# Optimization experiments

Measured on AMD Instinct MI355X. Metric: run time of the kernel, lower is better.

Reference implementation:

```python
"""Bidirectional hybrid encoder trunk: DEPTH interleaved pre-norm residual layers.

Layer i uses token mixer (i mod 3): 0 = 2-D neighbourhood attention over the
token grid, 1 = short gated depthwise convolution mixer, 2 = grouped-query
attention with qk-RMSNorm and 2-D axial rotary positions. Every layer is then
followed by a gated MLP with a centred depthwise convolution between the
up-projection and the activation. A final RMSNorm closes the trunk.

Inputs: x (BATCH, SEQ, D_MODEL) float32 plus per-layer / per-mixer parameters
stacked on a leading layer axis. Output: (BATCH, SEQ, D_MODEL).
"""
import jax, jax.numpy as jnp
from jax import lax

D_MODEL = 2048
BATCH = 8
SEQ = 2048
DEPTH = 4

N_MIXERS = 3
GRID_W = 64
HEAD_DIM = 128
EPS = 1e-6
NEG_INF = -1e30
NA_HEADS = D_MODEL // HEAD_DIM
NA_WIN_R = 8
NA_WIN_C = 16
SC_WIDTH = 3
GQA_Q_HEADS = D_MODEL // HEAD_DIM
GQA_KV_HEADS = GQA_Q_HEADS // 4
GQA_GROUP = GQA_Q_HEADS // GQA_KV_HEADS
Q_BLOCK = 128
ROPE_THETA = 10000.0
D_FF = ((8 * D_MODEL // 3 + 255) // 256) * 256
FFN_CONV_WIDTH = 3


def rms_norm(x, g):
    xf = x.astype(jnp.float32)
    y = xf * lax.rsqrt(jnp.mean(xf * xf, axis=-1, keepdims=True) + EPS)
    return (y * g.astype(jnp.float32)).astype(x.dtype)


def dwconv_centered(x, w):
    """Centred depthwise conv over positions, zero padded. x (B,S,C), w (K,C)."""
    k = w.shape[0]
    pad = k // 2
    s = x.shape[1]
    xp = jnp.pad(x, ((0, 0), (pad, k - 1 - pad), (0, 0)))
    out = xp[:, 0:s] * w[0]
    for i in range(1, k):
        out = out + xp[:, i:i + s] * w[i]
    return out


def neighborhood_attention(x, w_qkv, rpb, w_o):
    """2-D neighbourhood attention, window min(8,ROWS) x 16 clamped inside the grid.
    x (B,S,D); w_qkv (D,3D); rpb (H, 2*NA_WIN_R-1, 2*NA_WIN_C-1); w_o (D,D)."""
    b, s, _ = x.shape
    rows = s // GRID_W
    wr = min(NA_WIN_R, rows)
    q, k, v = jnp.split(x @ w_qkv, 3, axis=-1)
    grid = lambda t: t.reshape(b, rows, GRID_W, NA_HEADS, HEAD_DIM)
    q = grid(q) * (HEAD_DIM ** -0.5)
    k, v = grid(k), grid(v)
    cols = jnp.arange(GRID_W)
    c_start = jnp.clip(cols - NA_WIN_C // 2, 0, GRID_W - NA_WIN_C)
    col_valid = (cols[None, :] >= c_start[:, None]) & (cols[None, :] < c_start[:, None] + NA_WIN_C)
    dc = jnp.clip(cols[None, :] - cols[:, None] + NA_WIN_C - 1, 0, 2 * NA_WIN_C - 2)
    rpb_cols = rpb[:, :, dc]

    def row_block(r):
        r_start = jnp.clip(r - NA_WIN_R // 2, 0, rows - wr)
        k_r = lax.dynamic_slice_in_dim(k, r_start, wr, axis=1)
        v_r = lax.dynamic_slice_in_dim(v, r_start, wr, axis=1)
        q_r = lax.dynamic_index_in_dim(q, r, axis=1, keepdims=False)
        dr = r_start + jnp.arange(wr) - r + NA_WIN_R - 1
        bias = jnp.transpose(rpb_cols[:, dr], (0, 2, 1, 3))
        sc = jnp.einsum('bqhd,bikhd->bhqik', q_r, k_r, preferred_element_type=jnp.float32)
        sc = sc + bias[None].astype(jnp.float32)
        sc = jnp.where(col_valid[:, None, :], sc, NEG_INF)
        p = jax.nn.softmax(sc.reshape(b, NA_HEADS, GRID_W, wr * GRID_W), axis=-1)
        p = p.reshape(b, NA_HEADS, GRID_W, wr, GRID_W).astype(v.dtype)
        return jnp.einsum('bhqik,bikhd->bqhd', p, v_r)

    out = lax.map(row_block, jnp.arange(rows))
    out = jnp.transpose(out, (1, 0, 2, 3, 4)).reshape(b, s, NA_HEADS * HEAD_DIM)
    return out @ w_o


def short_conv_mixer(x, w_in, conv_w, w_out):
    """y = W_out(B * conv3(C * h)), [B, C, h] = W_in x."""
    gb, gc, h = jnp.split(x @ w_in, 3, axis=-1)
    return (gb * dwconv_centered(gc * h, conv_w)) @ w_out


def axial_rope_tables(s):
    t = jnp.arange(s)
    row = (t // GRID_W).astype(jnp.float32)[:, None]
    col = (t % GRID_W).astype(jnp.float32)[:, None]
    half = HEAD_DIM // 2
    inv = ROPE_THETA ** (-jnp.arange(0, half, 2, dtype=jnp.float32) / half)
    ang = jnp.concatenate([row * inv, row * inv, col * inv, col * inv], axis=-1)
    return jnp.cos(ang), jnp.sin(ang)


def rotate_half_axial(x):
    lead = x.shape[:-1]
    xs = x.reshape(*lead, 2, 2, HEAD_DIM // 4)
    x1, x2 = xs[..., 0, :], xs[..., 1, :]
    return jnp.stack([-x2, x1], axis=-2).reshape(*lead, HEAD_DIM)


def apply_axial_rope(x, cos, sin):
    xf = x.astype(jnp.float32)
    return (xf * cos[:, None, :] + rotate_half_axial(xf) * sin[:, None, :]).astype(x.dtype)


def gqa_axial_attention(x, w_qkv, q_norm, k_norm, w_o):
    """Bidirectional GQA, per-head RMSNorm on q/k, 2-D axial rotary, 128-query blocks."""
    b, s, _ = x.shape
    qkv = x @ w_qkv
    nq = GQA_Q_HEADS * HEAD_DIM
    nk = GQA_KV_HEADS * HEAD_DIM
    q = qkv[..., :nq].reshape(b, s, GQA_Q_HEADS, HEAD_DIM)
    k = qkv[..., nq:nq + nk].reshape(b, s, GQA_KV_HEADS, HEAD_DIM)
    v = qkv[..., nq + nk:].reshape(b, s, GQA_KV_HEADS, HEAD_DIM)
    cos, sin = axial_rope_tables(s)
    q = apply_axial_rope(rms_norm(q, q_norm), cos, sin) * (HEAD_DIM ** -0.5)
    k = apply_axial_rope(rms_norm(k, k_norm), cos, sin)
    qb = q.reshape(b, s // Q_BLOCK, Q_BLOCK, GQA_KV_HEADS, GQA_GROUP, HEAD_DIM)

    def block(q_blk):
        sc = jnp.einsum('bqkgd,bskd->bkgqs', q_blk, k, preferred_element_type=jnp.float32)
        p = jax.nn.softmax(sc, axis=-1).astype(v.dtype)
        return jnp.einsum('bkgqs,bskd->bqkgd', p, v)

    out = lax.map(block, jnp.moveaxis(qb, 1, 0))
    out = jnp.moveaxis(out, 0, 1).reshape(b, s, nq)
    return out @ w_o


def conv_glu_ffn(x, w_up, conv_w, conv_b, w_down):
    """[g, u] = dwconv3(W_up x) + b; out = W_down(silu(g) * u)."""
    h = dwconv_centered(x @ w_up, conv_w) + conv_b
    g, u = jnp.split(h, 2, axis=-1)
    return (jax.nn.silu(g) * u) @ w_down


def setup_inputs(seed: int = 0) -> dict:
    key = jax.random.key(seed)
    ks = iter(jax.random.split(key, 32))
    n_a, n_b, n_c = (len(range(m, DEPTH, N_MIXERS)) for m in range(N_MIXERS))

    def w(shape, fan_in):
        return jax.random.normal(next(ks), shape, jnp.float32) * (fan_in ** -0.5)

    def gain(shape):
        return 1.0 + 0.02 * jax.random.normal(next(ks), shape, jnp.float32)

    gqa_cols = (GQA_Q_HEADS + 2 * GQA_KV_HEADS) * HEAD_DIM
    return {
        "x": jax.random.normal(next(ks), (BATCH, SEQ, D_MODEL), jnp.float32),
        "mix_norm": gain((DEPTH, D_MODEL)),
        "ffn_norm": gain((DEPTH, D_MODEL)),
        "final_norm": gain((D_MODEL,)),
        "na_w_qkv": w((n_a, D_MODEL, 3 * NA_HEADS * HEAD_DIM), D_MODEL),
        "na_rpb": 0.1 * jax.random.normal(next(ks), (n_a, NA_HEADS, 2 * NA_WIN_R - 1, 2 * NA_WIN_C - 1), jnp.float32),
        "na_w_o": w((n_a, NA_HEADS * HEAD_DIM, D_MODEL), NA_HEADS * HEAD_DIM),
        "sc_w_in": w((n_b, D_MODEL, 3 * D_MODEL), D_MODEL),
        "sc_conv_w": w((n_b, SC_WIDTH, D_MODEL), SC_WIDTH),
        "sc_w_out": w((n_b, D_MODEL, D_MODEL), D_MODEL),
        "gqa_w_qkv": w((n_c, D_MODEL, gqa_cols), D_MODEL),
        "gqa_q_norm": gain((n_c, HEAD_DIM)),
        "gqa_k_norm": gain((n_c, HEAD_DIM)),
        "gqa_w_o": w((n_c, GQA_Q_HEADS * HEAD_DIM, D_MODEL), GQA_Q_HEADS * HEAD_DIM),
        "ffn_w_up": w((DEPTH, D_MODEL, 2 * D_FF), D_MODEL),
        "ffn_conv_w": w((DEPTH, FFN_CONV_WIDTH, 2 * D_FF), FFN_CONV_WIDTH),
        "ffn_conv_b": 0.01 * jax.random.normal(next(ks), (DEPTH, 2 * D_FF), jnp.float32),
        "ffn_w_down": w((DEPTH, D_FF, D_MODEL), D_FF),
    }


def reference(x, mix_norm, ffn_norm, final_norm, na_w_qkv, na_rpb, na_w_o,
              sc_w_in, sc_conv_w, sc_w_out, gqa_w_qkv, gqa_q_norm, gqa_k_norm,
              gqa_w_o, ffn_w_up, ffn_conv_w, ffn_conv_b, ffn_w_down):
    h = x
    for i in range(DEPTH):
        m, j = i % N_MIXERS, i // N_MIXERS
        a = rms_norm(h, mix_norm[i])
        if m == 0:
            mixed = neighborhood_attention(a, na_w_qkv[j], na_rpb[j], na_w_o[j])
        elif m == 1:
            mixed = short_conv_mixer(a, sc_w_in[j], sc_conv_w[j], sc_w_out[j])
        else:
            mixed = gqa_axial_attention(a, gqa_w_qkv[j], gqa_q_norm[j], gqa_k_norm[j], gqa_w_o[j])
        h = h + mixed
        h = h + conv_glu_ffn(rms_norm(h, ffn_norm[i]), ffn_w_up[i], ffn_conv_w[i],
                             ffn_conv_b[i], ffn_w_down[i])
    return rms_norm(h, final_norm)
```

## Files before the change

kernel.hip:

```cpp
#include <hip/hip_runtime.h>
#include <hip/hip_cooperative_groups.h>
#include <cstdio>
#include <cstdint>
namespace cg = cooperative_groups;

#define LAS __attribute__((address_space(3)))
typedef unsigned short bf16_t;
typedef short bf16x8 __attribute__((ext_vector_type(8)));
typedef short s16x4 __attribute__((ext_vector_type(4)));
typedef float f32x4 __attribute__((ext_vector_type(4)));
typedef float f32x2 __attribute__((ext_vector_type(2)));
typedef float f32x16 __attribute__((ext_vector_type(16)));
typedef unsigned u32x4 __attribute__((ext_vector_type(4)));
typedef unsigned u32x2 __attribute__((ext_vector_type(2)));

constexpr int DM = 2048, NB = 8, SEQ = 2048, MT = NB * SEQ  , DEPTH = 4, HD = 128;
constexpr int GRID_W = 64, GRID_R = SEQ / GRID_W  ;
constexpr int NA_N = 3 * DM  , GQ_N = 3072, DFF = 5632, UP_N = 2 * DFF  ;
constexpr float EPS = 1e-6f;
constexpr int RTAB_OFF = 132096;

constexpr size_t SZ_W6144 = (size_t)6144 * 2048 * 2, SZ_W2048 = (size_t)2048 * 2048 * 2, SZ_W3072 = (size_t)3072 * 2048 * 2;
constexpr size_t SZ_WUP = (size_t)UP_N * 2048 * 2, SZ_WDN = (size_t)2048 * DFF * 2;
constexpr size_t WS_NAQKV = 0;
// ... 423 lines not shown
#undef SBAR
}

struct Params {
    const float* x; const float* mix_norm; const float* ffn_norm; const float* final_norm;
    const float* na_w_qkv; const float* na_rpb; const float* na_w_o;
    const float* sc_w_in; const float* sc_conv_w; const float* sc_w_out;
    const float* gqa_w_qkv; const float* gqa_q_norm; const float* gqa_k_norm; const float* gqa_w_o;
    const float* ffn_w_up; const float* ffn_conv_w; const float* ffn_conv_b; const float* ffn_w_down;
    float* out; unsigned char* ws;
};

constexpr int NTHREADS = 512, NWAVES = 8;
constexpr int CTLW_OFF = RTAB_OFF + 11 * 1024;
constexpr int LDS_BYTES = CTLW_OFF + 1024;

__device__ __forceinline__ void transpose_item(const float* __restrict__ W, const float* __restrict__ gain, int K, int N, bf16_t* __restrict__ WT, LAS float* scr, int item, int lane) {
    const int nblk = N / 32, kb = item / nblk, nb = item % nblk, k0 = 64 * kb, n0 = 32 * nb;
#pragma unroll 8
    for (int i = 0; i < 32; ++i) { const int kk = 2 * i + (lane >> 5); scr[kk * 33 + (lane & 31)] = W[(size_t)(k0 + kk) * N + n0 + (lane & 31)]; }
    asm volatile("s_waitcnt lgkmcnt(0)" ::: "memory");
    const int c = lane & 7;
    f32x4 g0 = {1.f, 1.f, 1.f, 1.f}, g1 = {1.f, 1.f, 1.f, 1.f};
    if (gain) { g0 = *(const f32x4*)(gain + k0 + 8 * c); g1 = *(const f32x4*)(gain + k0 + 8 * c + 4); }
#pragma unroll
    for (int j = 0; j < 4; ++j) { const int n = (lane >> 3) + 8 * j; const LAS float* s = scr + (8 * c) * 33 + n;
        u32x4 o; o.x = cvt_pk_bf16(s[0 * 33] * g0.x, s[1 * 33] * g0.y); o.y = cvt_pk_bf16(s[2 * 33] * g0.z, s[3 * 33] * g0.w); o.z = cvt_pk_bf16(s[4 * 33] * g1.x, s[5 * 33] * g1.y); o.w = cvt_pk_bf16(s[6 * 33] * g1.z, s[7 * 33] * g1.w);
        *(u32x4*)(WT + (size_t)(n0 + n) * K + k0 + 8 * c) = o; }
    asm volatile("s_waitcnt lgkmcnt(0)" ::: "memory");
}
__device__ __forceinline__ void convert_matrix(const float* W, const float* gain, int K, int N, bf16_t* WT, LAS float* scr, int gw, int ngw, int lane) {
    const int items = (K / 64) * (N / 32);
    for (int it = gw; it < items; it += ngw) transpose_item(W, gain, K, N, WT, scr, it, lane);
}
__device__ __forceinline__ void unpack8(const u32x4 w, float* f);
__device__ __forceinline__ void x_prep_rows(const float* X, bf16_t* XH, float* rstd, int gw, int ngw, int lane) {
    for (int m = gw; m < MT; m += ngw) {
        const f32x4* xr = (const f32x4*)(X + (size_t)m * DM) + lane;
        f32x4 v[8]; float s = 0.f;
#pragma unroll
        for (int j = 0; j < 8; ++j) { v[j] = xr[64 * j]; s += (v[j].x * v[j].x + v[j].y * v[j].y) + (v[j].z * v[j].z + v[j].w * v[j].w); }
        s = wave_sum(s);
        if (lane == 0) rstd[m] = rsqrtf(s * (1.f / DM) + EPS);
        u32x2* h8 = (u32x2*)(XH + (size_t)m * DM) + lane;
#pragma unroll
        for (int j = 0; j < 8; ++j) { u32x2 w; w.x = cvt_pk_bf16(v[j].x, v[j].y); w.y = cvt_pk_bf16(v[j].z, v[j].w); h8[64 * j] = w; }
    }
}
__device__ __forceinline__ void rstd_pass(const float* Pg, float* rstdg, int gtid, int gthreads, int tok0) {
    const float* P = Pg + tok0; float* rstd = rstdg + tok0;
    for (int r = gtid >> 3; r < SEQ; r += gthreads >> 3) {
        const int part = gtid & 7; float sq = 0.f;
#pragma unroll
        for (int i = 0; i < 4; ++i) sq += P[(size_t)(part * 4 + i) * MT + r];
        sq += shx<1>(sq); sq += shx<2>(sq); sq += shx<4>(sq);
        if (part == 0) rstd[r] = rsqrtf(sq * (1.f / DM) + EPS);
    }
}
__device__ __forceinline__ void rmsnorm_rows_f32(const bf16_t* Xg, const float* __restrict__ g, float* Og, int gw, int ngw, int lane, int tok0) {
    const bf16_t* X = Xg + (size_t)tok0 * DM; float* O = Og + (size_t)tok0 * DM;
    for (int m = gw; m < SEQ; m += ngw) {
        const u32x4* xr = (const u32x4*)(X + (size_t)m * DM) + lane;
        float v[4][8]; float s = 0.f;
#pragma unroll
        for (int j = 0; j < 4; ++j) { unpack8(xr[64 * j], v[j]);
#pragma unroll
            for (int e = 0; e < 8; ++e) s += v[j][e] * v[j][e]; }
        const float rstd = rsqrtf(wave_sum(s) * (1.f / DM) + EPS);
        float* o = O + (size_t)m * DM;
#pragma unroll
        for (int j = 0; j < 4; ++j) { const f32x4 g0 = *(const f32x4*)(g + 512 * j + 8 * lane), g1 = *(const f32x4*)(g + 512 * j + 8 * lane + 4);
            *(f32x4*)(o + 512 * j + 8 * lane) = (f32x4){v[j][0] * rstd * g0.x, v[j][1] * rstd * g0.y, v[j][2] * rstd * g0.z, v[j][3] * rstd * g0.w};
            *(f32x4*)(o + 512 * j + 8 * lane + 4) = (f32x4){v[j][4] * rstd * g1.x, v[j][5] * rstd * g1.y, v[j][6] * rstd * g1.z, v[j][7] * rstd * g1.w}; }
    }
}

__device__ __forceinline__ void unpack8(const u32x4 w, float* f) {
    f[0] = bf_lo(w.x); f[1] = bf_hi(w.x); f[2] = bf_lo(w.y); f[3] = bf_hi(w.y); f[4] = bf_lo(w.z); f[5] = bf_hi(w.z); f[6] = bf_lo(w.w); f[7] = bf_hi(w.w);
}
__device__ __forceinline__ u32x4 pack8(const float* f) {
    u32x4 w; w.x = cvt_pk_bf16(f[0], f[1]); w.y = cvt_pk_bf16(f[2], f[3]); w.z = cvt_pk_bf16(f[4], f[5]); w.w = cvt_pk_bf16(f[6], f[7]); return w;
}

__device__ __forceinline__ void sc_conv_phase(const bf16_t* U, const float* __restrict__ cw, bf16_t* Y, int gtid, int gthreads, int tok0) {
    constexpr int CH = 16, R = 8, NG = DM / 8, NITEM = (SEQ / CH) * NG;
    const u32x4 zero = {0u, 0u, 0u, 0u};
    for (int it = gtid; it < NITEM; it += gthreads) {
        const int c8 = it % NG, t0 = tok0 + (it / NG) * CH, col = c8 * 8;
        float w0[8], w1[8], w2[8];
#pragma unroll
        for (int e = 0; e < 8; e += 4) { *(f32x4*)(w0 + e) = *(const f32x4*)(cw + col + e); *(f32x4*)(w1 + e) = *(const f32x4*)(cw + DM + col + e); *(f32x4*)(w2 + e) = *(const f32x4*)(cw + 2 * DM + col + e); }
        float zp[8], zc[8];
        {
            const bf16_t* r = U + (size_t)(t0 - 1) * NA_N + col;
            u32x4 pa = zero, pb = zero;
            if ((t0 % SEQ) != 0) { pa = *(const u32x4*)(r + DM); pb = *(const u32x4*)(r + 2 * DM); }
            const u32x4 ca = *(const u32x4*)(r + NA_N + DM), cb = *(const u32x4*)(r + NA_N + 2 * DM);
            float a[8], b[8]; unpack8(pa, a); unpack8(pb, b);
#pragma unroll
            for (int e = 0; e < 8; ++e) zp[e] = a[e] * b[e];
            unpack8(ca, a); unpack8(cb, b);
#pragma unroll
            for (int e = 0; e < 8; ++e) zc[e] = a[e] * b[e];
        }
        for (int k = 0; k < CH / R; ++k) {
            u32x4 na[R], nb[R], gbv[R];
#pragma unroll
            for (int r_ = 0; r_ < R; ++r_) { const int t = t0 + k * R + r_; const bf16_t* r = U + (size_t)t * NA_N + col;
                gbv[r_] = *(const u32x4*)r;
                if (((t + 1) % SEQ) != 0) { na[r_] = *(const u32x4*)(r + NA_N + DM); nb[r_] = *(const u32x4*)(r + NA_N + 2 * DM); } else { na[r_] = zero; nb[r_] = zero; } }
#pragma unroll
            for (int r_ = 0; r_ < R; ++r_) { const int t = t0 + k * R + r_;
                float a[8], b[8], zn[8], gb[8], y[8]; unpack8(na[r_], a); unpack8(nb[r_], b); unpack8(gbv[r_], gb);
#pragma unroll
                for (int e = 0; e < 8; ++e) zn[e] = a[e] * b[e];
#pragma unroll
                for (int e = 0; e < 8; ++e) y[e] = gb[e] * (w0[e] * zp[e] + w1[e] * zc[e] + w2[e] * zn[e]);
                *(u32x4*)(Y + (size_t)t * DM + col) = pack8(y);
#pragma unroll
                for (int e = 0; e < 8; ++e) { zp[e] = zc[e]; zc[e] = zn[e]; } }
        }
    }
}

__device__ __forceinline__ void glu_fix_phase(const bf16_t* RAW, const float* __restrict__ cw, const float* __restrict__ cb, bf16_t* ACT, int gtid, int gthreads, int blk0) {
    constexpr int NG = DFF / 8, NITEM = (SEQ / 64) * 2 * NG;
    const u32x4 zero = {0u, 0u, 0u, 0u};
    for (int it = gtid; it < NITEM; it += gthreads) {
        const int c8 = it % NG, rest = it / NG, which = rest & 1, blk = blk0 + (rest >> 1), col = c8 * 8;
        const int t = 64 * blk + (which ? 63 : 0);
        const bf16_t* rc = RAW + ((size_t)blk * 4 + (which ? 3 : 0)) * UP_N + col;
        const bf16_t* rp = which ? rc - UP_N : rc - UP_N;
        const bf16_t* rn = which ? rc + UP_N : rc + UP_N;
        const bool has_p = which ? true : (t % SEQ) != 0, has_n = which ? ((t + 1) % SEQ) != 0 : true;
        u32x4 gp = zero, up = zero, gn = zero, un = zero;
        if (has_p) { gp = *(const u32x4*)rp; up = *(const u32x4*)(rp + DFF); }
        if (has_n) { gn = *(const u32x4*)rn; un = *(const u32x4*)(rn + DFF); }
        const u32x4 gc = *(const u32x4*)rc, uc = *(const u32x4*)(rc + DFF);
        float a[8], b[8], c[8], y[8], w0[8], w1[8], w2[8], bb[8], hg[8];
#pragma unroll
        for (int e = 0; e < 8; e += 4) { *(f32x4*)(w0 + e) = *(const f32x4*)(cw + col + e); *(f32x4*)(w1 + e) = *(const f32x4*)(cw + UP_N + col + e); *(f32x4*)(w2 + e) = *(const f32x4*)(cw + 2 * UP_N + col + e); *(f32x4*)(bb + e) = *(const f32x4*)(cb + col + e); }
        unpack8(gp, a); unpack8(gc, b); unpack8(gn, c);
#pragma unroll
        for (int e = 0; e < 8; ++e) hg[e] = w0[e] * a[e] + w1[e] * b[e] + w2[e] * c[e] + bb[e];
#pragma unroll
        for (int e = 0; e < 8; e += 4) { *(f32x4*)(w0 + e) = *(const f32x4*)(cw + DFF + col + e); *(f32x4*)(w1 + e) = *(const f32x4*)(cw + UP_N + DFF + col + e); *(f32x4*)(w2 + e) = *(const f32x4*)(cw + 2 * UP_N + DFF + col + e); *(f32x4*)(bb + e) = *(const f32x4*)(cb + DFF + col + e); }
        unpack8(up, a); unpack8(uc, b); unpack8(un, c);
#pragma unroll
        for (int e = 0; e < 8; ++e) { const float hu = w0[e] * a[e] + w1[e] * b[e] + w2[e] * c[e] + bb[e];
            const float sg = __builtin_amdgcn_rcpf(1.f + __builtin_amdgcn_exp2f(-1.4426950408889634f * hg[e])); y[e] = hg[e] * sg * hu; }
        *(u32x4*)(ACT + (size_t)t * DFF + col) = pack8(y);
    }
}

__device__ __forceinline__ void gqa_prep_phase(bf16_t* QKVg, const float* __restrict__ qn, const float* __restrict__ kn, int gw, int ngw, int lane, int tok0) {
    bf16_t* QKV = QKVg + (size_t)tok0 * GQ_N;
    const int sub = lane & 15, q4 = lane >> 4, sec = sub >> 3, half = (sub >> 2) & 1, i0 = 8 * (sub & 3);
    float inv[8], gq[8], gk[8], gqp[8], gkp[8];
#pragma unroll
    for (int j = 0; j < 8; ++j) { inv[j] = __builtin_amdgcn_exp2f(-(float)(i0 + j) * (13.287712379549449f / 32.f)) * 0.15915494309189535f;
        gq[j] = qn[8 * sub + j]; gqp[j] = qn[8 * (sub ^ 4) + j]; gk[j] = kn[8 * sub + j]; gkp[j] = kn[8 * (sub ^ 4) + j]; }
    const float sgn = half ? 1.f : -1.f;
    constexpr int NSTEP = SEQ * 20 / 4;
    int st = gw;
    u32x4 raw = {0u, 0u, 0u, 0u};
    if (st < NSTEP) { const int it = st * 4 + q4; raw = *(const u32x4*)(QKV + (size_t)(it / 20) * GQ_N + (it % 20) * HD + 8 * sub); }
    for (; st < NSTEP; st += ngw) {
        const int it = st * 4 + q4, t = it / 20, hh = it % 20;
        bf16_t* p = QKV + (size_t)t * GQ_N + hh * HD + 8 * sub;
        u32x4 nraw = {0u, 0u, 0u, 0u};
        if (st + ngw < NSTEP) { const int it2 = (st + ngw) * 4 + q4; nraw = *(const u32x4*)(QKV + (size_t)(it2 / 20) * GQ_N + (it2 % 20) * HD + 8 * sub); }
        float x[8], xp[8], o[8]; unpack8(raw, x);
        u32x4 praw; praw.x = shxu<4>(raw.x); praw.y = shxu<4>(raw.y); praw.z = shxu<4>(raw.z); praw.w = shxu<4>(raw.w);
        unpack8(praw, xp);
        float ss = 0.f;
#pragma unroll
        for (int j = 0; j < 8; ++j) ss += x[j] * x[j];
        ss += shx<1>(ss); ss += shx<2>(ss); ss += shx<4>(ss); ss += shx<8>(ss);
        const float rstd = rsqrtf(ss * (1.f / HD) + EPS);
        const int pos = t % SEQ; const float pf = (float)(sec == 0 ? pos / GRID_W : pos % GRID_W);
        const bool isq = hh < 16;
#pragma unroll
        for (int j = 0; j < 8; ++j) { const float y = x[j] * rstd * (isq ? gq[j] : gk[j]), yp = xp[j] * rstd * (isq ? gqp[j] : gkp[j]);
            const float rev = pf * inv[j]; const float sn = __builtin_amdgcn_sinf(rev), cs = __builtin_amdgcn_cosf(rev);
            o[j] = y * cs + sgn * yp * sn; }
        *(u32x4*)p = pack8(o);
        raw = nraw;
    }
}

#define XB_TMO      128
#define XB_XCNT(j)  (256  + 64 * (j))
#define XB_XSUB(j)  (1280 + 64 * (j))
#define XB_XGEN(j)  (2304 + 64 * (j))
#define XB_TOP      3328
#define XB_TOPGEN   3392
#define XCD_BAR_WORDS 3456
#define XB_SPIN_CAP (1u << 20)
__device__ __forceinline__ unsigned xb_ld(unsigned* p)              { return __hip_atomic_load(p, __ATOMIC_RELAXED, __HIP_MEMORY_SCOPE_AGENT); }
__device__ __forceinline__ unsigned xb_add(unsigned* p, unsigned v) { return __hip_atomic_fetch_add(p, v, __ATOMIC_RELAXED, __HIP_MEMORY_SCOPE_AGENT); }
__device__ __forceinline__ unsigned xb_xcc_id() { return (unsigned)__builtin_amdgcn_s_getreg((3 << 11) | 20) & 0xFu; }
#define XB_SPIN(cond, bar) do { unsigned _sp = 0; while (cond) { __builtin_amdgcn_s_sleep(1); \
    if ((++_sp & 255u) == 0u) { if (xb_ld(&(bar)[XB_TMO])) break; if (_sp > XB_SPIN_CAP) { atomicAdd(&(bar)[XB_TMO], 1u); break; } } } } while (0)
struct XcdBarrier { unsigned* bar; unsigned x; volatile LAS unsigned* st; };
__device__ __forceinline__ XcdBarrier xcd_barrier_post(unsigned* bar, volatile LAS unsigned* st) {
    XcdBarrier b; b.bar = bar; b.x = xb_xcc_id(); b.st = st;
    if (threadIdx.x == 0) (void)xb_add(&bar[XB_XCNT(b.x)], 1u);
    return b;
}
__device__ __forceinline__ void xcd_barrier_complete(unsigned* bar, unsigned x, unsigned& nloc, unsigned& nx) {
    const unsigned G = 256u;
    unsigned sum, cnt, mine, sp = 0u;
    for (;;) {
        sum = 0u; cnt = 0u; mine = 0u;
#pragma unroll
        for (unsigned j = 0; j < 16; ++j) { const unsigned c = xb_ld(&bar[XB_XCNT(j)]); sum += c; cnt += (c > 0u) ? 1u : 0u; mine = (j == x) ? c : mine; }
        if (sum == G) break;
        __builtin_amdgcn_s_sleep(1);
        if ((++sp & 255u) == 0u) { if (xb_ld(&bar[XB_TMO])) break; if (sp > XB_SPIN_CAP) { atomicAdd(&bar[XB_TMO], 1u); break; } }
    }
    nloc = mine > 0u ? mine : 1u; nx = cnt > 0u ? cnt : 1u;
}
__device__ __forceinline__ void xcd_barrier(const XcdBarrier& b, bool t0) {
    asm volatile("s_waitcnt vmcnt(0)" ::: "memory");
    __syncthreads();
    if (t0) {
        unsigned* bar = b.bar;
        __builtin_amdgcn_s_waitcnt(0);
        unsigned nloc = b.st[0], nx = b.st[1];
        if (nloc == 0u) { xcd_barrier_complete(bar, b.x, nloc, nx); b.st[0] = nloc; b.st[1] = nx; }
        const unsigned old = xb_add(&bar[XB_XSUB(b.x)], 1u);
        const unsigned gen = old / nloc;
        if (old + 1u == (gen + 1u) * nloc) {
            __builtin_amdgcn_fence(__ATOMIC_RELEASE, "agent");
            asm volatile("s_waitcnt vmcnt(0)" ::: "memory");
            const unsigned og = xb_add(&bar[XB_TOP], 1u);
            const unsigned tg = og / nx;
            if (og + 1u == (tg + 1u) * nx) xb_add(&bar[XB_TOPGEN], 1u);
            else XB_SPIN(xb_ld(&bar[XB_TOPGEN]) == tg, bar);
            __builtin_amdgcn_fence(__ATOMIC_ACQUIRE, "agent");
            xb_add(&bar[XB_XGEN(b.x)], 1u);
            asm volatile("s_waitcnt vmcnt(0)" ::: "memory");
        } else {
            XB_SPIN(xb_ld(&bar[XB_XGEN(b.x)]) == gen, bar);
            __builtin_amdgcn_fence(__ATOMIC_ACQUIRE, "agent");
            asm volatile("s_waitcnt vmcnt(0)" ::: "memory");
        }
    }
    __syncthreads();
}

__device__ __forceinline__ void xcc_local_barrier(unsigned* bar, unsigned x, unsigned nloc, bool t0) {
    asm volatile("s_waitcnt vmcnt(0)" ::: "memory");
    __syncthreads();
    if (t0) {
        __builtin_amdgcn_s_waitcnt(0);
        const unsigned old = xb_add(&bar[XB_XSUB(x)], 1u);
        const unsigned gen = old / nloc;
        if (old + 1u == (gen + 1u) * nloc) xb_add(&bar[XB_XGEN(x)], 1u);
        else XB_SPIN(xb_ld(&bar[XB_XGEN(x)]) == gen, bar);
        __builtin_amdgcn_fence(__ATOMIC_ACQUIRE, "agent");
        asm volatile("s_waitcnt vmcnt(0)" ::: "memory");
    }
    __syncthreads();
}

__device__ __forceinline__ int ctlw_read(LAS unsigned char* ldsl, int idx) { int off = CTLW_OFF + 4 * idx; asm volatile("" : "+v"(off)); return __builtin_amdgcn_readfirstlane((int)*(volatile LAS unsigned*)(ldsl + off)); }

typedef const __attribute__((address_space(4))) Params* CParams;
__device__ __forceinline__ CParams kp() { CParams q = (CParams)__builtin_amdgcn_kernarg_segment_ptr(); asm volatile("" : "+s"(q)); return q; }
#define LANE_ (tid_fresh(wave_s) & 63)
#define WAVE_ (wave_s)
#define GW_ ((int)blockIdx.x * NWAVES + WAVE_)
#define NGW_ (256 * NWAVES)
#define GTID_ ((int)blockIdx.x * NTHREADS + tid_fresh(wave_s))
#define GTHR_ (256 * NTHREADS)
#define CTLW_ ((volatile LAS unsigned*)(ldsl + CTLW_OFF))
#define VX_ ctlw_read(ldsl, 2)
#define VR_ ctlw_read(ldsl, 3)
#define LGW_ (VR_ * NWAVES + WAVE_)
#define LNGW_ (32 * NWAVES)
#define LGTID_ (VR_ * NTHREADS + tid_fresh(wave_s))
#define LGTHR_ (32 * NTHREADS)
#define TOK0_ (VX_ * SEQ)
#define ACTM_ ((bf16_t*)(kp()->ws + WS_ACT) + (size_t)VX_ * SEQ * (DFF - DM))
#define BIGG_ ((bf16_t*)(kp()->ws + WS_BIG) + (size_t)VX_ * SEQ * (NA_N - GQ_N))

__global__ void __launch_bounds__(NTHREADS, 2) fwd_megakernel(Params p_unused) {
    extern __shared__ __attribute__((aligned(16))) unsigned char lds[];
    cg::grid_group grid = cg::this_grid();
    LAS unsigned char* ldsl = (LAS unsigned char*)lds;
    constexpr int G = 256;
    const int wave_s = __builtin_amdgcn_readfirstlane(threadIdx.x >> 6);
    if (threadIdx.x < 8) ((volatile LAS unsigned*)(ldsl + CTLW_OFF))[threadIdx.x] = 0u;
    __syncthreads();
    if (threadIdx.x == 0) {
        unsigned* bar = (unsigned*)(kp()->ws + WS_CTL); const unsigned x = xb_xcc_id();
        const unsigned rank = xb_add(&bar[XB_XCNT(x)], 1u);
        CTLW_[2] = x; CTLW_[3] = rank;
    }
#define XBAR() do { if (ctlw_read(ldsl, 4) != 0) xcc_local_barrier((unsigned*)(kp()->ws + WS_CTL), (unsigned)VX_, 32u, tid_fresh(wave_s) == 0); \
    else { XcdBarrier xb_; xb_.bar = (unsigned*)(kp()->ws + WS_CTL); xb_.x = xb_xcc_id(); xb_.st = (volatile LAS unsigned*)(ldsl + CTLW_OFF); xcd_barrier(xb_, tid_fresh(wave_s) == 0); } } while (0)

    {
        const int lane = LANE_; LAS float* scr = (LAS float*)(ldsl + WAVE_ * 8704);
        unsigned char* ws = kp()->ws;
        convert_matrix(kp()->na_w_qkv, kp()->mix_norm, DM, NA_N, (bf16_t*)(ws + WS_NAQKV), scr, GW_, NGW_, LANE_);
        convert_matrix(kp()->na_w_qkv + (size_t)DM * NA_N, kp()->mix_norm + 3 * DM, DM, NA_N, (bf16_t*)(ws + WS_NAQKV + SZ_W6144), scr, GW_, NGW_, LANE_);
        convert_matrix(kp()->na_w_o, nullptr, DM, DM, (bf16_t*)(ws + WS_NAO), scr, GW_, NGW_, LANE_);
        convert_matrix(kp()->na_w_o + (size_t)DM * DM, nullptr, DM, DM, (bf16_t*)(ws + WS_NAO + SZ_W2048), scr, GW_, NGW_, LANE_);
        convert_matrix(kp()->sc_w_in, kp()->mix_norm + DM, DM, NA_N, (bf16_t*)(ws + WS_SCIN), scr, GW_, NGW_, LANE_);
        convert_matrix(kp()->sc_w_out, nullptr, DM, DM, (bf16_t*)(ws + WS_SCOUT), scr, GW_, NGW_, LANE_);
        convert_matrix(kp()->gqa_w_qkv, kp()->mix_norm + 2 * DM, DM, GQ_N, (bf16_t*)(ws + WS_GQKV), scr, GW_, NGW_, LANE_);
        convert_matrix(kp()->gqa_w_o, nullptr, DM, DM, (bf16_t*)(ws + WS_GO), scr, GW_, NGW_, LANE_);
        for (int l = 0; l < DEPTH; ++l) {
            convert_matrix(kp()->ffn_w_up + (size_t)l * DM * UP_N, kp()->ffn_norm + l * DM, DM, UP_N, (bf16_t*)(ws + WS_UP + l * SZ_WUP), scr, GW_, NGW_, LANE_);
            convert_matrix(kp()->ffn_w_down + (size_t)l * DFF * DM, nullptr, DFF, DM, (bf16_t*)(ws + WS_DN + l * SZ_WDN), scr, GW_, NGW_, LANE_);
        }
        x_prep_rows(kp()->x, (bf16_t*)(ws + WS_XH), (float*)(ws + WS_RSTD), GW_, NGW_, LANE_);
    }
    if (kp()->ws == nullptr) grid.sync();
    { XcdBarrier xb_; xb_.bar = (unsigned*)(kp()->ws + WS_CTL); xb_.x = xb_xcc_id(); xb_.st = (volatile LAS unsigned*)(ldsl + CTLW_OFF); xcd_barrier(xb_, tid_fresh(wave_s) == 0); }
    {
        if (tid_fresh(wave_s) == 0) { unsigned* bar = (unsigned*)(kp()->ws + WS_CTL); bool ok = true;
            for (unsigned jj = 0; jj < 16; ++jj) ok = ok && (xb_ld(&bar[XB_XCNT(jj)]) == (jj < 8 ? 32u : 0u));
            if (ok) CTLW_[4] = 1u; else { CTLW_[2] = blockIdx.x % 8u; CTLW_[3] = blockIdx.x / 8u; CTLW_[4] = 0u; } }
        __syncthreads();
    }

    for (int layer = 0; layer < DEPTH; ++layer) {
        const int mixer = layer % 3, j = layer / 3;
        {
            unsigned char* ws = kp()->ws;
            const bf16_t* Wt = mixer == 0 ? (const bf16_t*)(ws + WS_NAQKV + j * SZ_W6144) : mixer == 1 ? (const bf16_t*)(ws + WS_SCIN) : (const bf16_t*)(ws + WS_GQKV);
            const int N = mixer == 2 ? GQ_N : NA_N;
            pg8::Gemm g{(const bf16_t*)(ws + WS_XH), Wt, MT, N, DM, (size_t)256 * DM * 2, (size_t)128 * DM * 2}; pg8::StaticOrder S; S.init(N, VX_, VR_);
            pg8::EpiBf16 E{mixer == 2 ? BIGG_ : (bf16_t*)(ws + WS_BIG), N, (const float*)(ws + WS_RSTD) + (size_t)(2 * layer) * MT};
            pg8::gemm_phase<pg8::EpiBf16>(ldsl, g, S, E, wave_s);
        }
        XBAR();
        if (mixer == 0) {
            for (int i = 0; i < 4; ++i) {
                const int v = VR_, rg = 2 * i + (v & 1), b = VX_, h = v >> 1;
                const int r0 = 4 * rg, kr0 = min(max(r0 - 4, 0), GRID_R - 8), klast = min(max(r0 - 1, 0), GRID_R - 8) + 7;
                int NT = klast - kr0 + 1; NT += (NT & 1);
                {
                    LAS float* btab = (LAS float*)(ldsl + att::SHM_BIAS);
                    const float* rpb = kp()->na_rpb + ((size_t)j * 16 + h) * 465;
                    for (int u = tid_fresh(wave_s); u < 15 * 128; u += NTHREADS) { const int dr = u >> 7; int d = (u & 127) - 48; d = d < 0 ? 0 : (d > 30 ? 30 : d); btab[u] = rpb[dr * 31 + d] * (1.f / att::SCALE); }
                }
                unsigned char* ws = kp()->ws;
                const bf16_t* base = (const bf16_t*)(ws + WS_BIG) + (size_t)b * SEQ * NA_N + h * HD;
                att::attn_body<true, NA_N, DM>(base + (size_t)r0 * GRID_W * NA_N, base + DM + (size_t)kr0 * GRID_W * NA_N, base + 2 * DM + (size_t)kr0 * GRID_W * NA_N,
                                               ACTM_ + ((size_t)b * SEQ + r0 * GRID_W) * DM + h * HD, NT, (char*)lds, r0, kr0, (const float*)(lds + att::SHM_BIAS), wave_s);
            }
        } else if (mixer == 1) {
            unsigned char* ws = kp()->ws;
            sc_conv_phase((const bf16_t*)(ws + WS_BIG), kp()->sc_conv_w, ACTM_, LGTID_, LGTHR_, TOK0_);
        } else {
            gqa_prep_phase(BIGG_, kp()->gqa_q_norm, kp()->gqa_k_norm, LGW_, LNGW_, LANE_, TOK0_);
            XBAR();
            for (int i = 0; i < 4; ++i) {
                const int w = VR_, b = VX_, kvh = i, h = kvh * 4 + (w >> 3), qb = w & 7;
                unsigned char* ws = kp()->ws;
                const bf16_t* base = BIGG_ + (size_t)b * SEQ * GQ_N;
                att::attn_body<false, GQ_N, DM>(base + (size_t)qb * 256 * GQ_N + h * HD, base + DM + kvh * HD, base + DM + 512 + kvh * HD,
                                                ACTM_ + ((size_t)b * SEQ + qb * 256) * DM + h * HD, SEQ / 64, (char*)lds, 0, 0, nullptr, wave_s);
            }
        }
        XBAR();
        {
            unsigned char* ws = kp()->ws;
            const bf16_t* Wt = mixer == 0 ? (const bf16_t*)(ws + WS_NAO + j * SZ_W2048) : mixer == 1 ? (const bf16_t*)(ws + WS_SCOUT) : (const bf16_t*)(ws + WS_GO);
            pg8::Gemm g{(const bf16_t*)ACTM_, Wt, MT, DM, DM, (size_t)256 * DM * 2, (size_t)128 * DM * 2}; pg8::StaticOrder S; S.init(DM, VX_, VR_);
            pg8::EpiRes E{(bf16_t*)(ws + WS_XH), DM, (float*)(ws + WS_SLOT) + (size_t)(2 * layer + 1) * 32 * MT, nullptr};
            pg8::gemm_phase<pg8::EpiRes>(ldsl, g, S, E, wave_s);
        }
        XBAR();
        rstd_pass((const float*)(kp()->ws + WS_SLOT) + (size_t)(2 * layer + 1) * 32 * MT, (float*)(kp()->ws + WS_RSTD) + (size_t)(2 * layer + 1) * MT, LGTID_, LGTHR_, TOK0_);
        XBAR();
        {
            unsigned char* ws = kp()->ws;
            pg8::Gemm g{(const bf16_t*)(ws + WS_XH), (const bf16_t*)(ws + WS_UP + layer * SZ_WUP), MT, UP_N, DM, (size_t)128 * DM * 2, (size_t)DFF * DM * 2}; pg8::StaticOrder S; S.init(UP_N, VX_, VR_);
            pg8::EpiGlu E{(bf16_t*)(ws + WS_ACT), (bf16_t*)(ws + WS_RAW), kp()->ffn_conv_w + (size_t)layer * 3 * UP_N, kp()->ffn_conv_b + (size_t)layer * UP_N, (const float*)(ws + WS_RSTD) + (size_t)(2 * layer + 1) * MT};
            pg8::gemm_phase<pg8::EpiGlu>(ldsl, g, S, E, wave_s);
        }
        XBAR();
        glu_fix_phase((const bf16_t*)(kp()->ws + WS_RAW), kp()->ffn_conv_w + (size_t)layer * 3 * UP_N, kp()->ffn_conv_b + (size_t)layer * UP_N, (bf16_t*)(kp()->ws + WS_ACT), LGTID_, LGTHR_, VX_ * (SEQ / 64));
        XBAR();
        {
            unsigned char* ws = kp()->ws;
            pg8::Gemm g{(const bf16_t*)(ws + WS_ACT), (const bf16_t*)(ws + WS_DN + layer * SZ_WDN), MT, DM, DFF, (size_t)256 * DFF * 2, (size_t)128 * DFF * 2}; pg8::StaticOrder S; S.init(DM, VX_, VR_);
            pg8::EpiRes E{(bf16_t*)(ws + WS_XH), DM, (float*)(ws + WS_SLOT) + (size_t)(2 * layer + 2) * 32 * MT, nullptr};
            pg8::gemm_phase<pg8::EpiRes>(ldsl, g, S, E, wave_s);
        }
        XBAR();
        if (layer + 1 < DEPTH) { rstd_pass((const float*)(kp()->ws + WS_SLOT) + (size_t)(2 * layer + 2) * 32 * MT, (float*)(kp()->ws + WS_RSTD) + (size_t)(2 * layer + 2) * MT, LGTID_, LGTHR_, TOK0_); XBAR(); }
    }
    rmsnorm_rows_f32((const bf16_t*)(kp()->ws + WS_XH), kp()->final_norm, kp()->out, LGW_, LNGW_, LANE_, TOK0_);
}

extern "C" void kernel_launch(void* const* d_in, const int* in_sizes, int n_in, void* d_out, int out_size, void* d_ws, size_t ws_size, hipStream_t stream) {
    static int grid_blocks = 0;
    if (grid_blocks == 0) {
        if (n_in != 18 || in_sizes[0] != MT * DM || out_size != MT * DM || ws_size < WS_END) {
            fprintf(stderr, "kernel_launch: unexpected shapes (n_in %d, in0 %d, out %d, ws %zu need %zu); nothing launched\n", n_in, n_in > 0 ? in_sizes[0] : -1, out_size, ws_size, (size_t)WS_END);
            grid_blocks = -1; return; }
        int dev = 0, cus = 0, per_cu = 0;
        (void)hipGetDevice(&dev);
        (void)hipDeviceGetAttribute(&cus, hipDeviceAttributeMultiprocessorCount, dev);
        if (hipFuncSetAttribute((const void*)fwd_megakernel, hipFuncAttributeMaxDynamicSharedMemorySize, LDS_BYTES) != hipSuccess) { fprintf(stderr, "kernel_launch: hipFuncSetAttribute failed\n"); grid_blocks = -1; return; }
        if (hipOccupancyMaxActiveBlocksPerMultiprocessor(&per_cu, (const void*)fwd_megakernel, NTHREADS, LDS_BYTES) != hipSuccess || per_cu < 1) { fprintf(stderr, "kernel_launch: occupancy query gave %d\n", per_cu); per_cu = 1; }
        (void)hipGetLastError();
        if (cus != 256) { fprintf(stderr, "kernel_launch: built for a 256-CU device, found %d CUs; nothing launched\n", cus); grid_blocks = -1; return; }
        grid_blocks = cus * 1;
        fprintf(stderr, "kernel_launch: cus %d per_cu %d grid %d\n", cus, per_cu, grid_blocks);
    }
    if (grid_blocks < 0) return;
    Params p{};
    p.x = (const float*)d_in[0]; p.mix_norm = (const float*)d_in[1]; p.ffn_norm = (const float*)d_in[2]; p.final_norm = (const float*)d_in[3];
    p.na_w_qkv = (const float*)d_in[4]; p.na_rpb = (const float*)d_in[5]; p.na_w_o = (const float*)d_in[6];
    p.sc_w_in = (const float*)d_in[7]; p.sc_conv_w = (const float*)d_in[8]; p.sc_w_out = (const float*)d_in[9];
    p.gqa_w_qkv = (const float*)d_in[10]; p.gqa_q_norm = (const float*)d_in[11]; p.gqa_k_norm = (const float*)d_in[12]; p.gqa_w_o = (const float*)d_in[13];
    p.ffn_w_up = (const float*)d_in[14]; p.ffn_conv_w = (const float*)d_in[15]; p.ffn_conv_b = (const float*)d_in[16]; p.ffn_w_down = (const float*)d_in[17];
    p.out = (float*)d_out; p.ws = (unsigned char*)d_ws;
    if (hipMemsetAsync((char*)d_ws + WS_CTL, 0, CTL_BYTES, stream) != hipSuccess) { fprintf(stderr, "kernel_launch: memset failed\n"); return; }
    void* args[] = {&p};
    hipError_t e = hipLaunchCooperativeKernel((const void*)fwd_megakernel, dim3(grid_blocks), dim3(NTHREADS), args, LDS_BYTES, stream);
    if (e != hipSuccess) fprintf(stderr, "cooperative launch failed: %s (grid %d)\n", hipGetErrorString(e), grid_blocks);
}
```

Before: 6.756 ms.

## Convert each layer's weights lazily at layer start and merge barriers

The upfront conversion of every layer's fp32 weights to bf16 is split so each layer converts only its own mixer and FFN weights at the top of that layer. The per-layer grid barrier now also serves the rstd pass, so the separate barrier after the rstd pass is dropped. The total conversion work is unchanged and there is one extra global barrier per layer. The main gain is removing a redundant barrier and spreading the conversion, which may make better use of cache. Layer 3 reconverts the NA weights with j=1, which matches the previous stacked layout. The caching of the XCD layout check is kept at layer 0.

New measurement: 6.693 ms (median of 2 runs). No clear change (-0.9%).

```diff
diff --git a/kernel.hip b/kernel.hip
--- a/kernel.hip
+++ b/kernel.hip
@@ -749,34 +749,32 @@
 #define XBAR() do { if (ctlw_read(ldsl, 4) != 0) xcc_local_barrier((unsigned*)(kp()->ws + WS_CTL), (unsigned)VX_, 32u, tid_fresh(wave_s) == 0); \
     else { XcdBarrier xb_; xb_.bar = (unsigned*)(kp()->ws + WS_CTL); xb_.x = xb_xcc_id(); xb_.st = (volatile LAS unsigned*)(ldsl + CTLW_OFF); xcd_barrier(xb_, tid_fresh(wave_s) == 0); } } while (0)
 
-    {
-        const int lane = LANE_; LAS float* scr = (LAS float*)(ldsl + WAVE_ * 8704);
-        unsigned char* ws = kp()->ws;
-        convert_matrix(kp()->na_w_qkv, kp()->mix_norm, DM, NA_N, (bf16_t*)(ws + WS_NAQKV), scr, GW_, NGW_, LANE_);
-        convert_matrix(kp()->na_w_qkv + (size_t)DM * NA_N, kp()->mix_norm + 3 * DM, DM, NA_N, (bf16_t*)(ws + WS_NAQKV + SZ_W6144), scr, GW_, NGW_, LANE_);
-        convert_matrix(kp()->na_w_o, nullptr, DM, DM, (bf16_t*)(ws + WS_NAO), scr, GW_, NGW_, LANE_);
-        convert_matrix(kp()->na_w_o + (size_t)DM * DM, nullptr, DM, DM, (bf16_t*)(ws + WS_NAO + SZ_W2048), scr, GW_, NGW_, LANE_);
-        convert_matrix(kp()->sc_w_in, kp()->mix_norm + DM, DM, NA_N, (bf16_t*)(ws + WS_SCIN), scr, GW_, NGW_, LANE_);
-        convert_matrix(kp()->sc_w_out, nullptr, DM, DM, (bf16_t*)(ws + WS_SCOUT), scr, GW_, NGW_, LANE_);
-        convert_matrix(kp()->gqa_w_qkv, kp()->mix_norm + 2 * DM, DM, GQ_N, (bf16_t*)(ws + WS_GQKV), scr, GW_, NGW_, LANE_);
-        convert_matrix(kp()->gqa_w_o, nullptr, DM, DM, (bf16_t*)(ws + WS_GO), scr, GW_, NGW_, LANE_);
-        for (int l = 0; l < DEPTH; ++l) {
-            convert_matrix(kp()->ffn_w_up + (size_t)l * DM * UP_N, kp()->ffn_norm + l * DM, DM, UP_N, (bf16_t*)(ws + WS_UP + l * SZ_WUP), scr, GW_, NGW_, LANE_);
-            convert_matrix(kp()->ffn_w_down + (size_t)l * DFF * DM, nullptr, DFF, DM, (bf16_t*)(ws + WS_DN + l * SZ_WDN), scr, GW_, NGW_, LANE_);
-        }
-        x_prep_rows(kp()->x, (bf16_t*)(ws + WS_XH), (float*)(ws + WS_RSTD), GW_, NGW_, LANE_);
-    }
-    if (kp()->ws == nullptr) grid.sync();
-    { XcdBarrier xb_; xb_.bar = (unsigned*)(kp()->ws + WS_CTL); xb_.x = xb_xcc_id(); xb_.st = (volatile LAS unsigned*)(ldsl + CTLW_OFF); xcd_barrier(xb_, tid_fresh(wave_s) == 0); }
-    {
-        if (tid_fresh(wave_s) == 0) { unsigned* bar = (unsigned*)(kp()->ws + WS_CTL); bool ok = true;
-            for (unsigned jj = 0; jj < 16; ++jj) ok = ok && (xb_ld(&bar[XB_XCNT(jj)]) == (jj < 8 ? 32u : 0u));
-            if (ok) CTLW_[4] = 1u; else { CTLW_[2] = blockIdx.x % 8u; CTLW_[3] = blockIdx.x / 8u; CTLW_[4] = 0u; } }
-        __syncthreads();
-    }
+    x_prep_rows(kp()->x, (bf16_t*)(kp()->ws + WS_XH), (float*)(kp()->ws + WS_RSTD), GW_, NGW_, LANE_);
+#define GBAR() do { XcdBarrier xb_; xb_.bar = (unsigned*)(kp()->ws + WS_CTL); xb_.x = xb_xcc_id(); xb_.st = (volatile LAS unsigned*)(ldsl + CTLW_OFF); xcd_barrier(xb_, tid_fresh(wave_s) == 0); } while (0)
 
     for (int layer = 0; layer < DEPTH; ++layer) {
         const int mixer = layer % 3, j = layer / 3;
+        {
+            LAS float* scr = (LAS float*)(ldsl + WAVE_ * 8704);
+            unsigned char* ws = kp()->ws;
+            const float* w_in = mixer == 0 ? kp()->na_w_qkv + (size_t)j * DM * NA_N : mixer == 1 ? kp()->sc_w_in : kp()->gqa_w_qkv;
+            const float* w_o = mixer == 0 ? kp()->na_w_o + (size_t)j * DM * DM : mixer == 1 ? kp()->sc_w_out : kp()->gqa_w_o;
+            bf16_t* d_in_ = mixer == 0 ? (bf16_t*)(ws + WS_NAQKV + j * SZ_W6144) : mixer == 1 ? (bf16_t*)(ws + WS_SCIN) : (bf16_t*)(ws + WS_GQKV);
+            bf16_t* d_o_ = mixer == 0 ? (bf16_t*)(ws + WS_NAO + j * SZ_W2048) : mixer == 1 ? (bf16_t*)(ws + WS_SCOUT) : (bf16_t*)(ws + WS_GO);
+            convert_matrix(w_in, kp()->mix_norm + layer * DM, DM, mixer == 2 ? GQ_N : NA_N, d_in_, scr, GW_, NGW_, LANE_);
+            convert_matrix(w_o, nullptr, DM, DM, d_o_, scr, GW_, NGW_, LANE_);
+            convert_matrix(kp()->ffn_w_up + (size_t)layer * DM * UP_N, kp()->ffn_norm + layer * DM, DM, UP_N, (bf16_t*)(ws + WS_UP + layer * SZ_WUP), scr, GW_, NGW_, LANE_);
+            convert_matrix(kp()->ffn_w_down + (size_t)layer * DFF * DM, nullptr, DFF, DM, (bf16_t*)(ws + WS_DN + layer * SZ_WDN), scr, GW_, NGW_, LANE_);
+        }
+        if (kp()->ws == nullptr) grid.sync();
+        GBAR();
+        if (layer == 0) {
+            if (tid_fresh(wave_s) == 0) { unsigned* bar = (unsigned*)(kp()->ws + WS_CTL); bool ok = true;
+                for (unsigned jj = 0; jj < 16; ++jj) ok = ok && (xb_ld(&bar[XB_XCNT(jj)]) == (jj < 8 ? 32u : 0u));
+                unsigned bx_ = blockIdx.x; asm volatile("" : "+s"(bx_));
+                if (ok) CTLW_[4] = 1u; else { CTLW_[2] = bx_ % 8u; CTLW_[3] = bx_ / 8u; CTLW_[4] = 0u; } }
+            __syncthreads();
+        }
         {
             unsigned char* ws = kp()->ws;
             const bf16_t* Wt = mixer == 0 ? (const bf16_t*)(ws + WS_NAQKV + j * SZ_W6144) : mixer == 1 ? (const bf16_t*)(ws + WS_SCIN) : (const bf16_t*)(ws + WS_GQKV);
@@ -842,7 +840,7 @@
             pg8::gemm_phase<pg8::EpiRes>(ldsl, g, S, E, wave_s);
         }
         XBAR();
-        if (layer + 1 < DEPTH) { rstd_pass((const float*)(kp()->ws + WS_SLOT) + (size_t)(2 * layer + 2) * 32 * MT, (float*)(kp()->ws + WS_RSTD) + (size_t)(2 * layer + 2) * MT, LGTID_, LGTHR_, TOK0_); XBAR(); }
+        if (layer + 1 < DEPTH) { rstd_pass((const float*)(kp()->ws + WS_SLOT) + (size_t)(2 * layer + 2) * 32 * MT, (float*)(kp()->ws + WS_RSTD) + (size_t)(2 * layer + 2) * MT, LGTID_, LGTHR_, TOK0_); }
     }
     rmsnorm_rows_f32((const bf16_t*)(kp()->ws + WS_XH), kp()->final_norm, kp()->out, LGW_, LNGW_, LANE_, TOK0_);
 }
```
